# Kernel optimization log

Hardware: AMD Instinct MI355X
Metric: run time of the kernel (lower is better)

## Reference

```python
import jax, jax.numpy as jnp
from jax import lax


D_MODEL = 1024
BATCH = 16
SEQ = 2048
DEPTH = 4
DEC_BATCH = 8
DEC_SEQ = 2048

HEAD_DIM = 64
HGRN_WIDTH = (3 * D_MODEL) // 8
HGRN_HEADS = HGRN_WIDTH // HEAD_DIM
RWKV_WIDTH = (3 * D_MODEL) // 8
RWKV_HEADS = RWKV_WIDTH // HEAD_DIM
CONV_WIDTH = D_MODEL - HGRN_WIDTH - RWKV_WIDTH
DECAY_LORA = 32
ICLR_LORA = 32
GATE_LORA = 64
CONV_KERNEL = 31
CONV_PAD = (CONV_KERNEL - 1) // 2
FFN_HIDDEN = 4 * D_MODEL
CHUNK = 32
LN_EPS = 1e-5
RMS_EPS = 1e-6
GN_EPS = 64e-5
DN_ALPHA = (2 * DEPTH) ** 0.25
DN_BETA = (8 * DEPTH) ** -0.25

N_HGRN_COLS = 5 * HGRN_WIDTH
N_RWKV_COLS = 3 * RWKV_WIDTH + 2 * DECAY_LORA + 2 * ICLR_LORA + GATE_LORA
N_CONV_COLS = 2 * CONV_WIDTH
N_IN = N_HGRN_COLS + N_RWKV_COLS + N_CONV_COLS
IN_SPLITS = (N_HGRN_COLS, N_HGRN_COLS + N_RWKV_COLS)
RWKV_SPLITS = (RWKV_WIDTH, 2 * RWKV_WIDTH, 3 * RWKV_WIDTH,
               3 * RWKV_WIDTH + 2 * DECAY_LORA,
               3 * RWKV_WIDTH + 2 * DECAY_LORA + 2 * ICLR_LORA)


def _layer_norm(x, g, b, eps=LN_EPS):
    xf = x.astype(jnp.float32)
    mu = jnp.mean(xf, -1, keepdims=True)
    var = jnp.mean(jnp.square(xf - mu), -1, keepdims=True)
    return ((xf - mu) * lax.rsqrt(var + eps) * g.astype(jnp.float32) + b.astype(jnp.float32)).astype(x.dtype)


def _fwd_bwd(t2):
    return jnp.stack([t2[0], jnp.flip(t2[1], axis=1)])


def _hgrn2_chunkwise(q, log_f, k, v):
    *lead, L, K = q.shape
    V = v.shape[-1]
    n = L // CHUNK
    def blk(t):
        return t.reshape(*lead, n, CHUNK, t.shape[-1])
    q, log_f, k, v = blk(q), blk(log_f), blk(k), blk(v)
    lam = jnp.cumsum(log_f, axis=-2)
    lam_end = lam[..., -1:, :]
    q_dec = q * jnp.exp(lam)
    k_inv = k * jnp.exp(-lam)
    k_end = k * jnp.exp(lam_end - lam)
    upto_t = jnp.tril(jnp.ones((CHUNK, CHUNK), dtype=bool))
    scores = jnp.where(upto_t, jnp.einsum('...tk,...sk->...ts', q_dec, k_inv), 0.0)
    o_intra = jnp.einsum('...ts,...sv->...tv', scores, v)
    d_state = jnp.einsum('...sk,...sv->...kv', k_end, v)
    block_decay = jnp.exp(lam_end[..., 0, :])

    def step(S, inp):
        dec, dS = inp
        return dec[..., None] * S + dS, S

    s0 = jnp.zeros((*lead, K, V), jnp.float32)
    _, s_in = lax.scan(step, s0, (jnp.moveaxis(block_decay, -2, 0), jnp.moveaxis(d_state, -3, 0)))
    s_in = jnp.moveaxis(s_in, 0, -3)
    o_inter = jnp.einsum('...tk,...kv->...tv', q_dec, s_in)
    return (o_intra + o_inter).reshape(*lead, L, V)


def _hgrn2_mixer(cols, lb, norm_g):
    B, L, _ = cols.shape
    q, f_fw, f_bw, inp, g = jnp.split(cols.astype(jnp.float32), 5, axis=-1)
    lb = lb.astype(jnp.float32)[:, None, None, :]
    f = lb + (1.0 - lb) * jax.nn.sigmoid(jnp.stack([f_fw, f_bw]))

    def heads(t2):
        t2 = _fwd_bwd(t2)
        return t2.reshape(2, B, L, HGRN_HEADS, HEAD_DIM).transpose(0, 1, 3, 2, 4)

    o = _hgrn2_chunkwise(heads(jnp.stack([q, q])), heads(jnp.log(f)), heads(1.0 - f),
                         heads(jnp.stack([inp, inp])))
    o = o[0] + jnp.flip(o[1], axis=2)
    o = o.transpose(0, 2, 1, 3)
    o = o * lax.rsqrt(jnp.mean(jnp.square(o), -1, keepdims=True) + RMS_EPS) \
        * norm_g.astype(jnp.float32).reshape(HGRN_HEADS, HEAD_DIM)
    return o.reshape(B, L, HGRN_WIDTH) * jax.nn.silu(g)


def _rwkv7_step(S, inp):
    r, decay, k, v, kk, a = inp
    sa = jnp.einsum('dbhvk,dbhk->dbhv', S, -kk)
    S = S * decay[..., None, :] + sa[..., None] * (kk * a)[..., None, :] + v[..., None] * k[..., None, :]
    o = jnp.einsum('dbhvk,dbhk->dbhv', S, r)
    return S, o


def _rwkv7_mixer(cols, shift_mu, w0, w_up, a0, a_up, g_up, k_k, k_a, r_k, gn_g, gn_b):
    B, L, _ = cols.shape
    H, K, W = RWKV_HEADS, HEAD_DIM, RWKV_WIDTH
    u = cols.astype(jnp.float32)
    u_prev = jnp.pad(u[:, :-1], ((0, 0), (1, 0), (0, 0)))
    u_next = jnp.pad(u[:, 1:], ((0, 0), (0, 1), (0, 0)))
    u = u + shift_mu[0] * (u_prev - u) + shift_mu[1] * (u_next - u)
    r, k, v, wd, ad, gd = jnp.split(u, list(RWKV_SPLITS), axis=-1)
    wd = jnp.tanh(wd).reshape(B, L, 2, DECAY_LORA)
    ad = ad.reshape(B, L, 2, ICLR_LORA)
    w = -jax.nn.softplus(-(w0[:, None, None, :] + jnp.einsum('bldr,drc->dblc', wd, w_up))) - 0.5
    decay = jnp.exp(-jnp.exp(w.astype(jnp.float32)))
    a = jax.nn.sigmoid((a0[:, None, None, :] + jnp.einsum('bldr,drc->dblc', ad, a_up)).astype(jnp.float32))
    g = jnp.einsum('blr,rc->blc', jax.nn.sigmoid(gd), g_up).astype(jnp.float32)
    kk = (k * k_k).reshape(B, L, H, K)
    kk = (kk / jnp.maximum(jnp.linalg.norm(kk, axis=-1, keepdims=True), 1e-12)).reshape(B, L, W)
    k_dir = (k * (1.0 + (a - 1.0) * k_a)).astype(jnp.float32)

    def seq(t2):
        t2 = _fwd_bwd(t2.astype(jnp.float32))
        return jnp.moveaxis(t2.reshape(2, B, L, H, K), 2, 0)

    def shared(t):
        return seq(jnp.stack([t, t]))

    s0 = jnp.zeros((2, B, H, K, K), jnp.float32)
    _, o = lax.scan(_rwkv7_step, s0, (shared(r), seq(decay), seq(k_dir), shared(v), shared(kk), seq(a)))
    o = jnp.moveaxis(o, 0, 2)
    o = o[0] + jnp.flip(o[1], axis=1)
    mu_o = jnp.mean(o, -1, keepdims=True)
    var_o = jnp.mean(jnp.square(o - mu_o), -1, keepdims=True)
    o = (o - mu_o) * lax.rsqrt(var_o + GN_EPS) * gn_g.reshape(H, K) + gn_b.reshape(H, K)
    rh = r.reshape(B, L, H, K)
    kh = (0.5 * (k_dir[0] + k_dir[1])).reshape(B, L, H, K)
    vh = v.reshape(B, L, H, K)
    bonus = jnp.sum(rh * kh * r_k, -1, keepdims=True) * vh
    return ((o + bonus).reshape(B, L, W) * g).astype(jnp.float32)


def _conv_mixer(cols, conv_w, conv_b, ln_g, ln_b):
    val, gate = jnp.split(cols, 2, axis=-1)
    z = val * jax.nn.sigmoid(gate)
    z = lax.conv_general_dilated(z, conv_w[:, None, :], window_strides=(1,),
                                 padding=[(CONV_PAD, CONV_PAD)],
                                 dimension_numbers=('NWC', 'WIO', 'NWC'),
                                 feature_group_count=CONV_WIDTH) + conv_b
    return jax.nn.silu(_layer_norm(z, ln_g, ln_b))


def _encode(x, ln_in_g, ln_in_b, hgrn_lb_logits, w_in, hgrn_norm_g, rwkv_shift_mu, rwkv_w0,
            rwkv_w_up, rwkv_a0, rwkv_a_up, rwkv_g_up, rwkv_k_k, rwkv_k_a, rwkv_r_k, rwkv_gn_g,
            rwkv_gn_b, conv_w, conv_b, conv_ln_g, conv_ln_b, w_out, ln1_g, ln1_b, w_ffn_up,
            w_ffn_down, ln2_g, ln2_b):
    x = _layer_norm(x, ln_in_g, ln_in_b)
    lb_all = jnp.cumsum(jax.nn.softmax(hgrn_lb_logits.astype(jnp.float32), axis=1), axis=1)[:, :DEPTH]
    for l in range(DEPTH):
        proj = jnp.einsum('bld,dn->bln', x, w_in[l])
        h_cols, r_cols, c_cols = jnp.split(proj, list(IN_SPLITS), axis=-1)
        y_h = _hgrn2_mixer(h_cols, lb_all[:, l], hgrn_norm_g[l]).astype(x.dtype)
        y_r = _rwkv7_mixer(r_cols, rwkv_shift_mu[l], rwkv_w0[l], rwkv_w_up[l], rwkv_a0[l],
                           rwkv_a_up[l], rwkv_g_up[l], rwkv_k_k[l], rwkv_k_a[l], rwkv_r_k[l],
                           rwkv_gn_g[l], rwkv_gn_b[l]).astype(x.dtype)
        y_c = _conv_mixer(c_cols, conv_w[l], conv_b[l], conv_ln_g[l], conv_ln_b[l]).astype(x.dtype)
        mix = jnp.concatenate([y_h, y_r, y_c], axis=-1)
        x = _layer_norm(DN_ALPHA * x + jnp.einsum('bld,de->ble', mix, w_out[l]), ln1_g[l], ln1_b[l])
        hid = jnp.square(jax.nn.relu(jnp.einsum('bld,df->blf', x, w_ffn_up[l])))
        x = _layer_norm(DN_ALPHA * x + jnp.einsum('blf,fd->bld', hid, w_ffn_down[l]), ln2_g[l], ln2_b[l])
    return x


def setup_inputs(seed: int = 0) -> dict:
    key = jax.random.key(seed)
    ks = jax.random.split(key, 32)
    f32 = jnp.float32
    D, W, R, C = D_MODEL, HGRN_WIDTH, RWKV_WIDTH, CONV_WIDTH

    def nrm(k, shape, scale):
        return scale * jax.random.normal(k, shape, f32)

    return {
        'x_prompt': nrm(ks[0], (BATCH, SEQ, D), 1.0),
        'x_sample': nrm(ks[1], (DEC_BATCH, DEC_SEQ, D), 1.0),
        'ln_in_g': 1.0 + nrm(ks[2], (D,), 0.02),
        'ln_in_b': nrm(ks[3], (D,), 0.02),
        'hgrn_lb_logits': nrm(ks[4], (2, DEPTH + 1, W), 0.1),
        'w_in': nrm(ks[5], (DEPTH, D, N_IN), D ** -0.5),
        'hgrn_norm_g': 1.0 + nrm(ks[6], (DEPTH, W), 0.02),
        'rwkv_shift_mu': jax.random.uniform(ks[7], (DEPTH, 2, N_RWKV_COLS), f32, 0.0, 0.5),
        'rwkv_w0': jax.random.uniform(ks[8], (DEPTH, 2, R), f32, -3.0, 1.0),
        'rwkv_w_up': nrm(ks[9], (DEPTH, 2, DECAY_LORA, R), 0.1 * DECAY_LORA ** -0.5),
        'rwkv_a0': nrm(ks[10], (DEPTH, 2, R), 0.5),
        'rwkv_a_up': nrm(ks[11], (DEPTH, 2, ICLR_LORA, R), 0.1 * ICLR_LORA ** -0.5),
        'rwkv_g_up': nrm(ks[12], (DEPTH, GATE_LORA, R), GATE_LORA ** -0.5),
        'rwkv_k_k': 0.85 + nrm(ks[13], (DEPTH, R), 0.05),
        'rwkv_k_a': 1.0 + nrm(ks[14], (DEPTH, R), 0.05),
        'rwkv_r_k': nrm(ks[15], (DEPTH, RWKV_HEADS, HEAD_DIM), 0.1),
        'rwkv_gn_g': 1.0 + nrm(ks[16], (DEPTH, R), 0.02),
        'rwkv_gn_b': nrm(ks[17], (DEPTH, R), 0.02),
        'conv_w': nrm(ks[18], (DEPTH, CONV_KERNEL, C), CONV_KERNEL ** -0.5),
        'conv_b': nrm(ks[19], (DEPTH, C), 0.02),
        'conv_ln_g': 1.0 + nrm(ks[20], (DEPTH, C), 0.02),
        'conv_ln_b': nrm(ks[21], (DEPTH, C), 0.02),
        'w_out': nrm(ks[22], (DEPTH, D, D), DN_BETA * D ** -0.5),
        'ln1_g': 1.0 + nrm(ks[23], (DEPTH, D), 0.02),
        'ln1_b': nrm(ks[24], (DEPTH, D), 0.02),
        'w_ffn_up': nrm(ks[25], (DEPTH, D, FFN_HIDDEN), DN_BETA * D ** -0.5),
        'w_ffn_down': nrm(ks[26], (DEPTH, FFN_HIDDEN, D), DN_BETA * FFN_HIDDEN ** -0.5),
        'ln2_g': 1.0 + nrm(ks[27], (DEPTH, D), 0.02),
        'ln2_b': nrm(ks[28], (DEPTH, D), 0.02),
    }


def reference(x_prompt, x_sample, ln_in_g, ln_in_b, hgrn_lb_logits, w_in, hgrn_norm_g, rwkv_shift_mu,
              rwkv_w0, rwkv_w_up, rwkv_a0, rwkv_a_up, rwkv_g_up, rwkv_k_k, rwkv_k_a, rwkv_r_k,
              rwkv_gn_g, rwkv_gn_b, conv_w, conv_b, conv_ln_g, conv_ln_b, w_out, ln1_g, ln1_b,
# ... rest of the reference not shown
```

## Files before the change

kernel.hip:

```cpp
#include <hip/hip_runtime.h>
#include <hip/hip_cooperative_groups.h>
#include <cstdio>
#include <cstdint>
namespace cg = cooperative_groups;

#define LAS __attribute__((address_space(3)))
typedef unsigned short bf16_t;
typedef short bf16x8 __attribute__((ext_vector_type(8)));
typedef float f32x4 __attribute__((ext_vector_type(4)));
typedef unsigned u32x4 __attribute__((ext_vector_type(4)));
typedef unsigned u32x2 __attribute__((ext_vector_type(2)));

constexpr int D = 1024, SEQL = 2048, NSEQ = 24, MROWS = NSEQ * SEQL, DEPTH = 4, FFN = 4096;
constexpr int NIN = 3776, NINP = 3840, PS = 4096;
constexpr int RW = 384, NRW = 1344;
constexpr int P_YC = 0, P_Q = 256, P_I = 640, P_FF = 1024, P_FB = 1408, P_G = 1792;
constexpr int P_RW = 2176, P_R = P_RW, P_K = P_RW + 384, P_V = P_RW + 768, P_WD = P_RW + 1152, P_AD = P_RW + 1216, P_GD = P_RW + 1280;
constexpr int P_CV = 3520, P_CG = 3776;
constexpr float LN_EPS = 1e-5f, RMS_EPS = 1e-6f, GN_EPS = 64e-5f;
constexpr float DN_ALPHA = 1.681792830507429f;

constexpr size_t OFF_WIN = 0, SZ_WIN = (size_t)NINP * D * 2;
constexpr size_t OFF_WOUT = OFF_WIN + SZ_WIN, SZ_WOUT = (size_t)D * D * 2;
constexpr size_t OFF_WUP = OFF_WOUT + SZ_WOUT, SZ_WUP = (size_t)FFN * D * 2;
constexpr size_t OFF_WDN = OFF_WUP + SZ_WUP, SZ_WDN = (size_t)FFN * D * 2;
constexpr size_t OFF_PROJ = OFF_WDN + SZ_WDN, SZ_PROJ = (size_t)MROWS * PS * 2;
constexpr size_t OFF_T = OFF_PROJ + SZ_PROJ, SZ_T = (size_t)MROWS * D * 2;
constexpr size_t WS_END = OFF_T + SZ_T;
constexpr int LDS_BYTES = 131072;
#define REP_SCAN 1
#define REP_COMB 1
#define REP_GIN 1
#define REP_UP 1
#define REP_SYNC 1
#define GSYNC() do { for (int r_ = 0; r_ < REP_SYNC; ++r_) grid.sync(); } while (0)

struct Params {
    const float* in[29];
    float* out;
    unsigned char* ws;
};

__device__ __forceinline__ float bf2f(bf16_t b) { return __uint_as_float(((unsigned)b) << 16); }
__device__ __forceinline__ unsigned f2bf(float f) { unsigned u = __float_as_uint(f); u += 0x7FFFu + ((u >> 16) & 1u); return u >> 16; }
__device__ __forceinline__ unsigned pk2(float lo, float hi) { return f2bf(lo) | (f2bf(hi) << 16); }
__device__ __forceinline__ float dpp_add(float v, const int ctrl_sel) {
    int r;
    switch (ctrl_sel) {
        case 0: r = __builtin_amdgcn_update_dpp(0, __float_as_int(v), 0xB1, 0xF, 0xF, true); break;
        case 1: r = __builtin_amdgcn_update_dpp(0, __float_as_int(v), 0x4E, 0xF, 0xF, true); break;
        case 2: r = __builtin_amdgcn_update_dpp(0, __float_as_int(v), 0x141, 0xF, 0xF, true); break;
        default: r = __builtin_amdgcn_update_dpp(0, __float_as_int(v), 0x140, 0xF, 0xF, true); break;
    }
    return v + __int_as_float(r);
}
__device__ __forceinline__ float wave_sum(float v) {
    v = dpp_add(v, 0); v = dpp_add(v, 1); v = dpp_add(v, 2); v = dpp_add(v, 3);
    { auto r = __builtin_amdgcn_permlane16_swap(__float_as_uint(v), __float_as_uint(v), false, false); v = __uint_as_float(r[0]) + __uint_as_float(r[1]); }
    { auto r = __builtin_amdgcn_permlane32_swap(__float_as_uint(v), __float_as_uint(v), false, false); v = __uint_as_float(r[0]) + __uint_as_float(r[1]); }
    return v;
}
__device__ __forceinline__ int opaque_tid() { int t = threadIdx.x; asm volatile("" : "+v"(t)); return t; }
__device__ __forceinline__ float sigmoidf_(float x) { return 1.0f / (1.0f + __expf(-x)); }
__device__ __forceinline__ float rdlane(float v, int l) { return __int_as_float(__builtin_amdgcn_readlane(__float_as_int(v), l)); }

namespace pg8 {
constexpr int BM = 256, BK = 64, HALF = 128, HTB = HALF * BK * 2, STAGE_BYTES = 8 * HTB, NXCD = 8, WGM = 8;
__device__ __forceinline__ int lds_byte(int r, int c) { const int st = (r >> 4) * 2 + (c >> 5), rr = r & 15, cc = c & 31, ob = rr * 64 + cc * 2; return st * 1024 + (ob ^ (((ob >> 9) & 1) << 5)); }
__device__ __forceinline__ void stage_rc(int b, int& R, int& C) { const int st = b / 1024, sb = b % 1024, swz = sb ^ (((sb >> 9) & 1) << 5); R = (st >> 1) * 16 + swz / 64; C = (st & 1) * 32 + (swz % 64) / 2; }
__device__ __forceinline__ int perm32(int rho) { const int n = rho >> 4, i = rho & 15; return 8 * (i >> 2) + 4 * n + (i & 3); }
struct Unit { int pm, pn; };
struct Gemm { const bf16_t* A; const bf16_t* Bt; int M, N, K, lda; };
struct StaticOrder {
    int nM, nN, nwg, G, c;
    __device__ void init(int M, int N, int G_, int c_) { nM = M / BM; nN = N / BM; nwg = nM * nN; G = G_; c = c_; }
    __device__ bool next(int i, Unit& u) const {
        const long L = (long)i * G + c; if (L >= nwg) return false;
        int wgid = (int)L; { const int q = nwg / NXCD, r = nwg % NXCD, xcd = wgid % NXCD, off = wgid / NXCD; wgid = (xcd < r ? xcd * (q + 1) : r * (q + 1) + (xcd - r) * q) + off; }
        const int nig = WGM * nN, gid = wgid / nig, fm = gid * WGM, gsz = (nM - fm) < WGM ? (nM - fm) : WGM;
        u.pm = fm + ((wgid % nig) % gsz); u.pn = (wgid % nig) / gsz; return true;
    }
};
__device__ __forceinline__ unsigned cvt_pk_bf16(float lo, float hi) { unsigned r; asm volatile("v_cvt_pk_bf16_f32 %0, %1, %2" : "=v"(r) : "v"(lo), "v"(hi)); return r; }

template <int ACT  > struct EpiBf16 {
    static constexpr bool PERM = true;
    bf16_t* O; int ldc;
    __device__ __forceinline__ void operator()(const f32x4 (&acc)[2][2][4][2], const Unit& u, int wr, int wc, int fr, int fq) const {
        const int row0 = u.pm * BM + wr * 64 + fr; const int col0 = u.pn * BM + wc * 32 + 8 * fq;
#pragma unroll
        for (int ai = 0; ai < 2; ++ai)
#pragma unroll
            for (int m = 0; m < 4; ++m) { bf16_t* rowp = O + (size_t)(row0 + ai * HALF + m * 16) * ldc + col0;
#pragma unroll
                for (int bj = 0; bj < 2; ++bj) { f32x4 v0 = acc[ai][bj][m][0], v1 = acc[ai][bj][m][1];
                    if (ACT == 1) {
#pragma unroll
                        for (int j = 0; j < 4; ++j) { float a = fmaxf(v0[j], 0.f), b = fmaxf(v1[j], 0.f); v0[j] = a * a; v1[j] = b * b; } }
                    u32x4 w; w.x = cvt_pk_bf16(v0[0], v0[1]); w.y = cvt_pk_bf16(v0[2], v0[3]); w.z = cvt_pk_bf16(v1[0], v1[1]); w.w = cvt_pk_bf16(v1[2], v1[3]);
                    *(u32x4*)(rowp + bj * HALF) = w; } }
    }
};
struct EpiResid {
    static constexpr bool PERM = false;
    float* C; int ldc; float alpha;
    __device__ __forceinline__ void operator()(const f32x4 (&acc)[2][2][4][2], const Unit& u, int wr, int wc, int fr, int fq) const {
        const int row0 = u.pm * BM + wr * 64 + fr, col0 = u.pn * BM + wc * 32 + 4 * fq;
#pragma unroll
        for (int ai = 0; ai < 2; ++ai)
#pragma unroll
            for (int m = 0; m < 4; ++m) { float* rowp = C + (size_t)(row0 + ai * HALF + m * 16) * ldc + col0;
                f32x4 old[2][2];
#pragma unroll
                for (int bj = 0; bj < 2; ++bj)
#pragma unroll
                    for (int n = 0; n < 2; ++n) old[bj][n] = *(const f32x4*)(rowp + bj * HALF + n * 16);
#pragma unroll
                for (int bj = 0; bj < 2; ++bj)
#pragma unroll
                    for (int n = 0; n < 2; ++n) *(f32x4*)(rowp + bj * HALF + n * 16) = old[bj][n] * alpha + acc[ai][bj][m][n]; }
    }
};

template <class Epi, class Sched>
__device__ __forceinline__ void gemm_phase(LAS unsigned char* lds, const Gemm g, const Sched& S, const Epi& E) {
    const int tid = opaque_tid(), wid = __builtin_amdgcn_readfirstlane(tid >> 6), lane = tid & 63, wr = wid >> 2, wc = wid & 3, fr = lane & 15, fq = lane >> 4;
    const int K = g.K, nt = K / BK, lda = g.lda;
    unsigned voffA[2], voffB[2];
#pragma unroll
    for (int i = 0; i < 2; ++i) { int R, C; stage_rc(tid * 16 + i * 8192, R, C); const int Rb = Epi::PERM ? ((R & ~31) + perm32(R & 31)) : R;
        voffA[i] = (unsigned)(R * lda + C) * 2u; voffB[i] = (unsigned)(Rb * K + C) * 2u; }
    const size_t kstep = (size_t)(BK * 2);
    const size_t hstepA = (size_t)HALF * lda * 2, hstepB = (size_t)HALF * K * 2;
    const size_t tstepA = 2 * hstepA, tstepB = 2 * hstepB;
    const unsigned ldsw = (unsigned)wid * 1024u;
    const int aoff = lds_byte(wr * 64 + fr, fq * 8), boff = lds_byte(wc * 32 + fr, fq * 8);
#define PG8_SA(b, h) (((b) * 2 + (h)) * HTB)
#define PG8_SB(b, h) ((4 + (b) * 2 + (h)) * HTB)
#define PG8_STAGE(bufoff, gbase, voff) do { _Pragma("unroll") for (int _i = 0; _i < 2; ++_i) \
        __builtin_amdgcn_global_load_lds((const unsigned*)((const char*)(gbase) + (voff)[_i]), (LAS unsigned*)(lds + (bufoff) + ldsw + _i * 8192), 16, 0, 0); } while (0)
#define PG8_LDA(dst, b, h) do { _Pragma("unroll") for (int m = 0; m < 4; ++m) _Pragma("unroll") for (int k = 0; k < 2; ++k) dst[m][k] = *(const LAS bf16x8*)(lds + PG8_SA(b, h) + aoff + m * 2048 + k * 1024); } while (0)
#define PG8_LDB(dst, b, h) do { _Pragma("unroll") for (int n = 0; n < 2; ++n) _Pragma("unroll") for (int k = 0; k < 2; ++k) dst[n][k] = *(const LAS bf16x8*)(lds + PG8_SB(b, h) + boff + n * 2048 + k * 1024); } while (0)
#define PG8_MMA(ai, bj, At, Bt) do { __builtin_amdgcn_s_setprio(1); _Pragma("unroll") for (int m = 0; m < 4; ++m) _Pragma("unroll") for (int n = 0; n < 2; ++n) _Pragma("unroll") for (int k = 0; k < 2; ++k) \
        acc[ai][bj][m][n] = __builtin_amdgcn_mfma_f32_16x16x32_bf16(Bt[n][k], At[m][k], acc[ai][bj][m][n], 0, 0, 0); __builtin_amdgcn_s_setprio(0); } while (0)
#define PG8_WAIT_V(n) asm volatile("s_waitcnt vmcnt(" #n ")" ::: "memory")
#define PG8_WAIT_L(n) asm volatile("s_waitcnt lgkmcnt(" #n ")" ::: "memory")
#define PG8_BAR __builtin_amdgcn_s_barrier()
#define PG8_SCHED __builtin_amdgcn_sched_barrier(0)
    Unit cur, nxt; int ui = 0;
    if (!S.next(0, cur)) return;
    f32x4 acc[2][2][4][2];
#pragma unroll
    for (int a = 0; a < 2; ++a)
#pragma unroll
        for (int b = 0; b < 2; ++b)
#pragma unroll
            for (int m = 0; m < 4; ++m)
#pragma unroll
                for (int n = 0; n < 2; ++n) acc[a][b][m][n] = (f32x4){0.f, 0.f, 0.f, 0.f};
    bf16x8 At[4][2], B0[2][2], B1[2][2];
    const char* cA = (const char*)g.A + (size_t)cur.pm * tstepA; const char* cB = (const char*)g.Bt + (size_t)cur.pn * tstepB;
    PG8_STAGE(PG8_SB(0, 0), cB, voffB); PG8_STAGE(PG8_SA(0, 0), cA, voffA); PG8_STAGE(PG8_SB(0, 1), cB + hstepB, voffB); PG8_STAGE(PG8_SA(0, 1), cA + hstepA, voffA);
    if (wr == 1) PG8_BAR;
    PG8_WAIT_V(4); PG8_BAR;
    PG8_STAGE(PG8_SB(1, 0), cB + kstep, voffB); PG8_STAGE(PG8_SA(1, 0), cA + kstep, voffA); PG8_STAGE(PG8_SB(1, 1), cB + hstepB + kstep, voffB);
    PG8_WAIT_V(6); PG8_BAR;
    for (;;) {
        const bool has_next = S.next(ui + 1, nxt);
        const char* nA = has_next ? (const char*)g.A + (size_t)nxt.pm * tstepA : cA; const char* nB = has_next ? (const char*)g.Bt + (size_t)nxt.pn * tstepB : cB;
        for (int t = 0; t < nt; t += 2) {
            const bool last = (t == nt - 2);
            const char* a1 = cA + (size_t)(t + 1) * kstep;
            const char* a2 = last ? nA : cA + (size_t)(t + 2) * kstep; const char* b2 = last ? nB : cB + (size_t)(t + 2) * kstep;
            const char* a3 = a2 + kstep; const char* b3 = b2 + kstep;
            PG8_LDB(B0, 0, 0); PG8_SCHED; PG8_LDA(At, 0, 0); PG8_STAGE(PG8_SA(1, 1), a1 + hstepA, voffA);
            PG8_WAIT_L(8); PG8_BAR; PG8_WAIT_L(0); PG8_MMA(0, 0, At, B0); PG8_BAR; PG8_SCHED;
            PG8_LDB(B1, 0, 1); PG8_STAGE(PG8_SB(0, 0), b2, voffB);
            PG8_BAR; PG8_WAIT_L(0); PG8_MMA(0, 1, At, B1); PG8_BAR;
            PG8_LDA(At, 0, 1); PG8_STAGE(PG8_SA(0, 0), a2, voffA);
            PG8_BAR; PG8_WAIT_L(0); PG8_MMA(1, 0, At, B0); PG8_BAR; PG8_SCHED;
            PG8_STAGE(PG8_SB(0, 1), b2 + hstepB, voffB);
            PG8_WAIT_V(6); PG8_BAR; PG8_MMA(1, 1, At, B1); PG8_BAR;
            PG8_LDB(B0, 1, 0); PG8_SCHED; PG8_LDA(At, 1, 0); PG8_STAGE(PG8_SA(0, 1), a2 + hstepA, voffA);
            PG8_WAIT_L(8); PG8_BAR; PG8_WAIT_L(0); PG8_MMA(0, 0, At, B0); PG8_BAR; PG8_SCHED;
            PG8_LDB(B1, 1, 1); PG8_STAGE(PG8_SB(1, 0), b3, voffB);
            PG8_BAR; PG8_WAIT_L(0); PG8_MMA(0, 1, At, B1); PG8_BAR;
            PG8_LDA(At, 1, 1); PG8_STAGE(PG8_SA(1, 0), a3, voffA);
            PG8_BAR; PG8_WAIT_L(0); PG8_MMA(1, 0, At, B0); PG8_BAR; PG8_SCHED;
            PG8_STAGE(PG8_SB(1, 1), b3 + hstepB, voffB);
            PG8_WAIT_V(6); PG8_BAR; PG8_MMA(1, 1, At, B1); PG8_BAR;
        }
        E(acc, cur, wr, wc, fr, fq);
        if (!has_next) break;
#pragma unroll
        for (int a = 0; a < 2; ++a)
#pragma unroll
            for (int b = 0; b < 2; ++b)
#pragma unroll
                for (int m = 0; m < 4; ++m)
#pragma unroll
                    for (int n = 0; n < 2; ++n) acc[a][b][m][n] = (f32x4){0.f, 0.f, 0.f, 0.f};
        cur = nxt; cA = nA; cB = nB; ++ui;
    }
    PG8_WAIT_V(0);
    if (wr == 0) PG8_BAR;
    PG8_BAR;
#undef PG8_SA
#undef PG8_SB
#undef PG8_STAGE
#undef PG8_LDA
#undef PG8_LDB
#undef PG8_MMA
#undef PG8_WAIT_V
#undef PG8_WAIT_L
#undef PG8_BAR
#undef PG8_SCHED
}
// ... 220 lines not shown
                o[lane] = f; o[64 + lane] = 1.f - f; o[128 + lane] = qv[i]; o[192 + lane] = ivv[i];
            }
        }
        __syncthreads();
        {
            HG_ISSUE(A, offk, 0); DSR32(ivn, offv, 768);
#pragma unroll 1
            for (int sl = 0; sl < HTC; ++sl) {
                const unsigned bk = offk + sl * 1024, nbk = bk + 1024, nbv = offv + (sl + 1) * 1024;
                LGKM0(); iv = ivn; HG_ISSUE(B, bk, 64); SCHEDB; oacc = (f32x4){0.f, 0.f, 0.f, 0.f}; HG_HALF(A, 0); SCHEDB;
                LGKM0(); HG_ISSUE(A, nbk, 0); DSR32(ivn, nbv, 768); SCHEDB; HG_HALF(B, 1); SCHEDB;
                const float oval = xsum32((oacc.x + oacc.y) + (oacc.z + oacc.w));
                const int s = chunk * HTC + sl, t = cdir ? SEQL - 1 - s : s;
                if (kp == 0) orow[(size_t)t * PS] = (bf16_t)f2bf(oval);
            }
            LGKM0();
        }
        __syncthreads();
    }
}

__device__ __forceinline__ void conv_wg(const Params& p, int l, int first, int stride, LAS unsigned char* lds) {
    const int tid = opaque_tid(), wave = tid >> 6, lane = tid & 63;
    LAS float* z = (LAS float*)lds;
    LAS float* ot = (LAS float*)(lds + 62 * 256 * 4);
    bf16_t* proj = (bf16_t*)(p.ws + OFF_PROJ);
    const int ch = tid & 255, half = tid >> 8;
    float w[31];
#pragma unroll
    for (int j = 0; j < 31; ++j) w[j] = p.in[18][(size_t)(l * 31 + j) * 256 + ch];
    const float cb = p.in[19][l * 256 + ch];
    const f32x4 lg = ((const f32x4*)(p.in[20] + l * 256))[lane], lbv = ((const f32x4*)(p.in[21] + l * 256))[lane];
    for (int tile = first; tile < MROWS / 32; tile += stride) {
        const int row0 = tile * 32, b = row0 / SEQL, t0 = row0 % SEQL;
        for (int r = half; r < 62; r += 2) { const int t = t0 - 15 + r; float zz = 0.f;
            if (t >= 0 && t < SEQL) { const bf16_t* pr = proj + ((size_t)b * SEQL + t) * PS; zz = bf2f(pr[P_CV + ch]) * sigmoidf_(bf2f(pr[P_CG + ch])); }
            z[r * 256 + ch] = zz; }
        __syncthreads();
#pragma unroll 4
        for (int tt = 0; tt < 16; ++tt) { const int tok = half * 16 + tt; float acc = cb;
#pragma unroll
            for (int j = 0; j < 31; ++j) acc += w[j] * z[(tok + j) * 256 + ch];
            ot[tok * 256 + ch] = acc; }
        __syncthreads();
#pragma unroll
        for (int q = 0; q < 4; ++q) { const int tok = wave * 4 + q;
            f32x4 v = *(const LAS f32x4*)(ot + tok * 256 + lane * 4);
            const float mean = wave_sum((v.x + v.y) + (v.z + v.w)) * (1.f / 256.f);
            v = v - mean;
            const float var = wave_sum((v.x * v.x + v.y * v.y) + (v.z * v.z + v.w * v.w)) * (1.f / 256.f);
            const float rstd = rsqrtf(var + LN_EPS);
            f32x4 y = v * rstd * lg + lbv;
            y.x = y.x * sigmoidf_(y.x); y.y = y.y * sigmoidf_(y.y); y.z = y.z * sigmoidf_(y.z); y.w = y.w * sigmoidf_(y.w);
            u32x2 wv; wv.x = pk2(y.x, y.y); wv.y = pk2(y.z, y.w);
            *(u32x2*)(proj + (size_t)(row0 + tok) * PS + P_YC + lane * 4) = wv; }
        __syncthreads();
    }
}

__device__ __forceinline__ void combine_phase(const Params& p, int l, int widx, int nw, LAS unsigned char* lds) {
    const int tid = opaque_tid(), lane = tid & 63;
    bf16_t* proj = (bf16_t*)(p.ws + OFF_PROJ);
    const bf16_t* o_r = (const bf16_t*)(p.ws + OFF_T);
    LAS unsigned* WA = (LAS unsigned*)lds;
    LAS unsigned* WG = (LAS unsigned*)(lds + 49152);
    {
        const float* aup = p.in[11] + (size_t)(l * 2 * 32) * RW; const float* gup = p.in[12] + (size_t)(l * 64) * RW;
        for (int i = tid; i < 2 * 32 * 3 * 64; i += 512) { const int ln = i & 63, hp = (i >> 6) % 3, dr = i / 192; const float* s = aup + (size_t)dr * RW + (2 * hp) * 64 + ln; WA[i] = pk2(s[0], s[64]); }
        for (int i = tid; i < 64 * 3 * 64; i += 512) { const int ln = i & 63, hp = (i >> 6) % 3, r = i / 192; const float* s = gup + (size_t)r * RW + (2 * hp) * 64 + ln; WG[i] = pk2(s[0], s[64]); }
    }
    __syncthreads();
    const float* mu0 = p.in[7] + (size_t)(l * 2 + 0) * NRW; const float* mu1 = mu0 + NRW;
    const float mad0 = mu0[1216 + lane], mad1 = mu1[1216 + lane], mgd0 = mu0[1280 + lane], mgd1 = mu1[1280 + lane];
    for (int g4 = widx; g4 < MROWS / 2; g4 += nw) {
        const int row0 = g4 * 2;
        float adv[2], sgv[2];
#pragma unroll
        for (int tt = 0; tt < 2; ++tt) { const int row = row0 + tt, t = row % SEQL; const bf16_t* pr = proj + (size_t)row * PS;
            const bool hp = t > 0, hn = t < SEQL - 1; const bf16_t* pp = hp ? pr - PS : pr; const bf16_t* pn = hn ? pr + PS : pr; const float fp = hp ? 1.f : 0.f, fn = hn ? 1.f : 0.f;
            const float ac = bf2f(pr[P_AD + lane]), ap = fp * bf2f(pp[P_AD + lane]), an = fn * bf2f(pn[P_AD + lane]);
            const float gc = bf2f(pr[P_GD + lane]), gp = fp * bf2f(pp[P_GD + lane]), gn = fn * bf2f(pn[P_GD + lane]);
            adv[tt] = ac + mad0 * (ap - ac) + mad1 * (an - ac);
            sgv[tt] = sigmoidf_(gc + mgd0 * (gp - gc) + mgd1 * (gn - gc)); }
        float A0[2][6], A1[2][6], G[2][6];
#pragma unroll
        for (int tt = 0; tt < 2; ++tt)
#pragma unroll
            for (int h = 0; h < 6; ++h) { A0[tt][h] = 0.f; A1[tt][h] = 0.f; G[tt][h] = 0.f; }
#pragma unroll 4
        for (int r = 0; r < 32; ++r) {
            float w0[6], w1[6];
#pragma unroll
            for (int hp = 0; hp < 3; ++hp) { const unsigned u0 = WA[(r * 3 + hp) * 64 + lane], u1 = WA[((32 + r) * 3 + hp) * 64 + lane];
                w0[2 * hp] = __uint_as_float(u0 << 16); w0[2 * hp + 1] = __uint_as_float(u0 & 0xffff0000u); w1[2 * hp] = __uint_as_float(u1 << 16); w1[2 * hp + 1] = __uint_as_float(u1 & 0xffff0000u); }
#pragma unroll
            for (int tt = 0; tt < 2; ++tt) { const float s0 = rdlane(adv[tt], r), s1 = rdlane(adv[tt], 32 + r);
#pragma unroll
                for (int h = 0; h < 6; ++h) { A0[tt][h] += s0 * w0[h]; A1[tt][h] += s1 * w1[h]; } }
        }
#pragma unroll 4
        for (int r = 0; r < 64; ++r) {
            float wg[6];
#pragma unroll
            for (int hp = 0; hp < 3; ++hp) { const unsigned u = WG[(r * 3 + hp) * 64 + lane]; wg[2 * hp] = __uint_as_float(u << 16); wg[2 * hp + 1] = __uint_as_float(u & 0xffff0000u); }
#pragma unroll
            for (int tt = 0; tt < 2; ++tt) { const float s = rdlane(sgv[tt], r);
#pragma unroll
                for (int h = 0; h < 6; ++h) G[tt][h] += s * wg[h]; }
        }
#pragma unroll
        for (int h = 0; h < 6; ++h) {
            const int c = h * 64 + lane;
            const float a00 = p.in[10][(l * 2 + 0) * RW + c], a01 = p.in[10][(l * 2 + 1) * RW + c], kac = p.in[14][l * RW + c];
            const float rk = p.in[15][(l * 6 + h) * 64 + lane], gng = p.in[16][l * RW + c], gnb = p.in[17][l * RW + c], ng = p.in[6][l * RW + c];
            const float mr0 = mu0[c], mr1 = mu1[c], mk0 = mu0[384 + c], mk1 = mu1[384 + c], mv0 = mu0[768 + c], mv1 = mu1[768 + c];
#pragma unroll
            for (int tt = 0; tt < 2; ++tt) { const int row = row0 + tt, t = row % SEQL; bf16_t* pr = proj + (size_t)row * PS;
                const bool hp = t > 0, hn = t < SEQL - 1; const bf16_t* pp = hp ? pr - PS : pr; const bf16_t* pn = hn ? pr + PS : pr; const float fp = hp ? 1.f : 0.f, fn = hn ? 1.f : 0.f;
                const float rc = bf2f(pr[P_R + c]), rp = fp * bf2f(pp[P_R + c]), rn = fn * bf2f(pn[P_R + c]);
                const float kc = bf2f(pr[P_K + c]), kp = fp * bf2f(pp[P_K + c]), kn = fn * bf2f(pn[P_K + c]);
                const float vc = bf2f(pr[P_V + c]), vp = fp * bf2f(pp[P_V + c]), vn = fn * bf2f(pn[P_V + c]);
                const float rs = rc + mr0 * (rp - rc) + mr1 * (rn - rc);
                const float ks = kc + mk0 * (kp - kc) + mk1 * (kn - kc);
                const float vs = vc + mv0 * (vp - vc) + mv1 * (vn - vc);
                const float a0 = sigmoidf_(a00 + A0[tt][h]), a1 = sigmoidf_(a01 + A1[tt][h]);
                const float kh = ks * (1.f + (0.5f * (a0 + a1) - 1.f) * kac);
                const float bsum = wave_sum(rs * kh * rk);
                const float o = bf2f(o_r[(size_t)row * RW + c]) + bf2f(o_r[((size_t)MROWS + row) * RW + c]);
                const float mean = wave_sum(o) * (1.f / 64.f); const float dlt = o - mean;
                const float var = wave_sum(dlt * dlt) * (1.f / 64.f);
                const float on = dlt * rsqrtf(var + GN_EPS) * gng + gnb;
                const float yr = (on + bsum * vs) * G[tt][h];
                const float oh = bf2f(pr[P_FF + c]) + bf2f(pr[P_FB + c]);
                const float ms = wave_sum(oh * oh) * (1.f / 64.f);
                const float gh = bf2f(pr[P_G + c]);
                const float yh = oh * rsqrtf(ms + RMS_EPS) * ng * (gh * sigmoidf_(gh));
                pr[P_I + c] = (bf16_t)f2bf(yr);
                pr[P_Q + c] = (bf16_t)f2bf(yh);
            }
        }
    }
}

__global__ void __launch_bounds__(512, 2) fwd_mega(Params p) {
    extern __shared__ __attribute__((aligned(16))) unsigned char smem_raw[];
    LAS unsigned char* lds = (LAS unsigned char*)smem_raw;
    cg::grid_group grid = cg::this_grid();
    const int tid = threadIdx.x, wave = tid >> 6, lane = tid & 63;
    const int G = gridDim.x, bid = blockIdx.x;
    const int widx = bid * 8 + wave, nw = G * 8;
    bf16_t* win_t = (bf16_t*)(p.ws + OFF_WIN); bf16_t* wout_t = (bf16_t*)(p.ws + OFF_WOUT); bf16_t* wup_t = (bf16_t*)(p.ws + OFF_WUP); bf16_t* wdn_t = (bf16_t*)(p.ws + OFF_WDN);
    bf16_t* proj = (bf16_t*)(p.ws + OFF_PROJ); bf16_t* xb = (bf16_t*)(p.ws + OFF_T); bf16_t* hid = proj;
    float* x = p.out;

    convert_weights(p, 0, lds, widx, nw);
    for (int row = widx; row < MROWS; row += nw) {
        const float* src = row < 16 * SEQL ? p.in[0] + (size_t)row * D : p.in[1] + (size_t)(row - 16 * SEQL) * D;
        ln_row(src, x + (size_t)row * D, xb + (size_t)row * D, p.in[2], p.in[3], lane);
    }
    GSYNC();
    for (int l = 0; l < DEPTH; ++l) {
        {
            pg8::Gemm g{xb, win_t, MROWS, NINP, D, D}; pg8::StaticOrder S; S.init(MROWS, NINP, G, bid);
            pg8::EpiBf16<0> E{proj + 256, PS};
            for (int rep = 0; rep < REP_GIN; ++rep) pg8::gemm_phase(lds, g, S, E);
        }
        GSYNC();
        for (int rep = 0; rep < REP_SCAN; ++rep) {
            if (bid < 144) rwkv_scan_wg(p, l, bid, lds);
            else if (bid < 216) { if (rep == 0) hgrn_scan_wg(p, l, bid - 144, lds); }
            else { }
        }
        GSYNC();
        conv_wg(p, l, bid, G, lds);
        for (int rep = 0; rep < REP_COMB; ++rep) combine_phase(p, l, widx, nw, lds);
        GSYNC();
        {
            pg8::Gemm g{proj, wout_t, MROWS, D, D, PS}; pg8::StaticOrder S; S.init(MROWS, D, G, bid);
            pg8::EpiResid E{x, D, DN_ALPHA};
            pg8::gemm_phase(lds, g, S, E);
        }
        GSYNC();
        for (int row = widx; row < MROWS; row += nw)
            ln_row(x + (size_t)row * D, x + (size_t)row * D, xb + (size_t)row * D, p.in[23] + l * D, p.in[24] + l * D, lane);
        GSYNC();
        for (int third = 0; third < 3; ++third) {
            constexpr int MT = MROWS / 3;
            {   pg8::Gemm g{xb + (size_t)third * MT * D, wup_t, MT, FFN, D, D}; pg8::StaticOrder S; S.init(MT, FFN, G, bid);
                pg8::EpiBf16<1> E{hid, FFN};
                for (int rep = 0; rep < REP_UP; ++rep) pg8::gemm_phase(lds, g, S, E); }
            GSYNC();
            {   pg8::Gemm g{hid, wdn_t, MT, D, FFN, FFN}; pg8::StaticOrder S; S.init(MT, D, G, bid);
                pg8::EpiResid E{x + (size_t)third * MT * D, D, DN_ALPHA};
                pg8::gemm_phase(lds, g, S, E); }
            GSYNC();
        }
        if (l + 1 < DEPTH) convert_weights(p, l + 1, lds, widx, nw);
        for (int row = widx; row < MROWS; row += nw)
            ln_row(x + (size_t)row * D, x + (size_t)row * D, xb + (size_t)row * D, p.in[27] + l * D, p.in[28] + l * D, lane);
        GSYNC();
    }
}

extern "C" void kernel_launch(void* const* d_in, const int* in_sizes, int n_in, void* d_out, int out_size, void* d_ws, size_t ws_size, hipStream_t stream) {
    static int grid = 0;
    if (grid == 0) {
        if (n_in != 29 || out_size != MROWS * D || ws_size < WS_END) { fprintf(stderr, "kernel_launch: unexpected shapes (n_in %d out %d ws %zu need %zu)\n", n_in, out_size, ws_size, (size_t)WS_END); grid = -1; return; }
        int dev = 0, cus = 0, per_cu = 0;
        hipGetDevice(&dev);
        hipDeviceGetAttribute(&cus, hipDeviceAttributeMultiprocessorCount, dev);
        if (hipFuncSetAttribute((const void*)fwd_mega, hipFuncAttributeMaxDynamicSharedMemorySize, LDS_BYTES) != hipSuccess) { fprintf(stderr, "kernel_launch: hipFuncSetAttribute failed\n"); grid = -1; return; }
        hipOccupancyMaxActiveBlocksPerMultiprocessor(&per_cu, (const void*)fwd_mega, 512, LDS_BYTES);
        (void)hipGetLastError();
        if (per_cu < 1) per_cu = 1;
        grid = cus;
        if (grid != 256) fprintf(stderr, "kernel_launch: note: %d CUs\n", grid);
    }
    if (grid < 0) return;
    Params p{};
    for (int i = 0; i < 29; ++i) p.in[i] = (const float*)d_in[i];
    p.out = (float*)d_out; p.ws = (unsigned char*)d_ws;
    void* args[] = {&p};
    hipError_t e = hipLaunchCooperativeKernel((const void*)fwd_mega, dim3(grid), dim3(512), args, LDS_BYTES, stream);
    if (e != hipSuccess) fprintf(stderr, "cooperative launch failed: %s (grid %d)\n", hipGetErrorString(e), grid);
}
```

Before: 15.62 ms.

## Replace cooperative grid.sync with hierarchical per-XCD atomic barrier

Replaces the cooperative-groups grid barrier used between phases with a custom two-level barrier. Blocks first arrive on a per-XCD counter, then one leader per XCD arrives on a top-level counter. Spinning with sleep and a timeout escape is meant to cut cross-die atomic contention and barrier latency. The cost is a memset of the barrier area per launch, extra LDS, and correctness risk from hand-rolled fences and the timeout path.

```diff
diff --git a/kernel.hip b/kernel.hip
--- a/kernel.hip
+++ b/kernel.hip
@@ -26,14 +26,15 @@
 constexpr size_t OFF_WDN = OFF_WUP + SZ_WUP, SZ_WDN = (size_t)FFN * D * 2;
 constexpr size_t OFF_PROJ = OFF_WDN + SZ_WDN, SZ_PROJ = (size_t)MROWS * PS * 2;
 constexpr size_t OFF_T = OFF_PROJ + SZ_PROJ, SZ_T = (size_t)MROWS * D * 2;
-constexpr size_t WS_END = OFF_T + SZ_T;
-constexpr int LDS_BYTES = 131072;
+constexpr size_t OFF_BAR = OFF_T + SZ_T, SZ_BAR = 3456 * 4;
+constexpr size_t WS_END = OFF_BAR + SZ_BAR;
+constexpr int LDS_BYTES = 131072 + 16;
 #define REP_SCAN 1
 #define REP_COMB 1
 #define REP_GIN 1
 #define REP_UP 1
 #define REP_SYNC 1
-#define GSYNC() do { for (int r_ = 0; r_ < REP_SYNC; ++r_) grid.sync(); } while (0)
+#define GSYNC() do { for (int r_ = 0; r_ < REP_SYNC; ++r_) xcd_barrier(xbar); } while (0)
 
 struct Params {
     const float* in[29];
@@ -63,6 +64,67 @@
 __device__ __forceinline__ int opaque_tid() { int t = threadIdx.x; asm volatile("" : "+v"(t)); return t; }
 __device__ __forceinline__ float sigmoidf_(float x) { return 1.0f / (1.0f + __expf(-x)); }
 __device__ __forceinline__ float rdlane(float v, int l) { return __int_as_float(__builtin_amdgcn_readlane(__float_as_int(v), l)); }
+
+#define XB_TMO      128
+#define XB_XCNT(j)  (256  + 64 * (j))
+#define XB_XSUB(j)  (1280 + 64 * (j))
+#define XB_XGEN(j)  (2304 + 64 * (j))
+#define XB_TOP      3328
+#define XB_TOPGEN   3392
+#define XCD_BAR_WORDS 3456
+#define XB_SPIN_CAP (1u << 22)
+__device__ __forceinline__ unsigned xb_ld(unsigned* p)              { return __hip_atomic_load(p, __ATOMIC_RELAXED, __HIP_MEMORY_SCOPE_AGENT); }
+__device__ __forceinline__ unsigned xb_add(unsigned* p, unsigned v) { return __hip_atomic_fetch_add(p, v, __ATOMIC_RELAXED, __HIP_MEMORY_SCOPE_AGENT); }
+__device__ __forceinline__ unsigned xb_xcc_id() { return (unsigned)__builtin_amdgcn_s_getreg((3 << 11) | 20) & 0xFu; }
+#define XB_SPIN(cond, bar) do { unsigned _sp = 0; while (cond) { __builtin_amdgcn_s_sleep(1); \
+    if ((++_sp & 255u) == 0u) { if (xb_ld(&(bar)[XB_TMO])) break; if (_sp > XB_SPIN_CAP) { atomicAdd(&(bar)[XB_TMO], 1u); break; } } } } while (0)
+struct XcdBarrier { unsigned* bar; unsigned x; volatile LAS unsigned* st; };
+__device__ __forceinline__ XcdBarrier xcd_barrier_post(unsigned* bar, volatile LAS unsigned* st) {
+    XcdBarrier b; b.bar = bar; b.x = xb_xcc_id(); b.st = st;
+    if (threadIdx.x == 0) (void)xb_add(&bar[XB_XCNT(b.x)], 1u);
+    return b;
+}
+__device__ __forceinline__ void xcd_barrier_complete(unsigned* bar, unsigned x, unsigned& nloc, unsigned& nx) {
+    const unsigned G = gridDim.x * gridDim.y * gridDim.z;
+    unsigned sum, cnt, mine, sp = 0u;
+    for (;;) {
+        sum = 0u; cnt = 0u; mine = 0u;
+#pragma unroll
+        for (unsigned j = 0; j < 16; ++j) { const unsigned c = xb_ld(&bar[XB_XCNT(j)]); sum += c; cnt += (c > 0u) ? 1u : 0u; mine = (j == x) ? c : mine; }
+        if (sum == G) break;
+        __builtin_amdgcn_s_sleep(1);
+        if ((++sp & 255u) == 0u) { if (xb_ld(&bar[XB_TMO])) break; if (sp > XB_SPIN_CAP) { atomicAdd(&bar[XB_TMO], 1u); break; } }
+    }
+    nloc = mine > 0u ? mine : 1u; nx = cnt > 0u ? cnt : 1u;
+}
+__device__ __forceinline__ void xcd_barrier(const XcdBarrier& b) {
+    asm volatile("s_waitcnt vmcnt(0)" ::: "memory");
+    __syncthreads();
+    if (threadIdx.x == 0) {
+        unsigned* bar = b.bar;
+        __builtin_amdgcn_s_waitcnt(0);
+        unsigned nloc = b.st[0], nx = b.st[1];
+        if (nloc == 0u) { xcd_barrier_complete(bar, b.x, nloc, nx); b.st[0] = nloc; b.st[1] = nx; }
+        const unsigned old = xb_add(&bar[XB_XSUB(b.x)], 1u);
+        const unsigned gen = old / nloc;
+        if (old + 1u == (gen + 1u) * nloc) {
+            __builtin_amdgcn_fence(__ATOMIC_RELEASE, "agent");
+            asm volatile("s_waitcnt vmcnt(0)" ::: "memory");
+            const unsigned og = xb_add(&bar[XB_TOP], 1u);
+            const unsigned tg = og / nx;
+            if (og + 1u == (tg + 1u) * nx) xb_add(&bar[XB_TOPGEN], 1u);
+            else XB_SPIN(xb_ld(&bar[XB_TOPGEN]) == tg, bar);
+            __builtin_amdgcn_fence(__ATOMIC_ACQUIRE, "agent");
+            xb_add(&bar[XB_XGEN(b.x)], 1u);
+            asm volatile("s_waitcnt vmcnt(0)" ::: "memory");
+        } else {
+            XB_SPIN(xb_ld(&bar[XB_XGEN(b.x)]) == gen, bar);
+            __builtin_amdgcn_fence(__ATOMIC_ACQUIRE, "agent");
+            asm volatile("s_waitcnt vmcnt(0)" ::: "memory");
+        }
+    }
+    __syncthreads();
+}
 
 namespace pg8 {
 constexpr int BM = 256, BK = 64, HALF = 128, HTB = HALF * BK * 2, STAGE_BYTES = 8 * HTB, NXCD = 8, WGM = 8;
@@ -589,13 +651,17 @@
     bf16_t* win_t = (bf16_t*)(p.ws + OFF_WIN); bf16_t* wout_t = (bf16_t*)(p.ws + OFF_WOUT); bf16_t* wup_t = (bf16_t*)(p.ws + OFF_WUP); bf16_t* wdn_t = (bf16_t*)(p.ws + OFF_WDN);
     bf16_t* proj = (bf16_t*)(p.ws + OFF_PROJ); bf16_t* xb = (bf16_t*)(p.ws + OFF_T); bf16_t* hid = proj;
     float* x = p.out;
+    volatile LAS unsigned* xst = (volatile LAS unsigned*)(lds + 131072);
+    if (tid == 0) { xst[0] = 0u; xst[1] = 0u; xst[2] = 0u; xst[3] = 0u; }
+    __syncthreads();
+    XcdBarrier xbar = xcd_barrier_post((unsigned*)(p.ws + OFF_BAR), xst);
 
     convert_weights(p, 0, lds, widx, nw);
     for (int row = widx; row < MROWS; row += nw) {
         const float* src = row < 16 * SEQL ? p.in[0] + (size_t)row * D : p.in[1] + (size_t)(row - 16 * SEQL) * D;
         ln_row(src, x + (size_t)row * D, xb + (size_t)row * D, p.in[2], p.in[3], lane);
     }
-    GSYNC();
+    grid.sync();
     for (int l = 0; l < DEPTH; ++l) {
         {
             pg8::Gemm g{xb, win_t, MROWS, NINP, D, D}; pg8::StaticOrder S; S.init(MROWS, NINP, G, bid);
@@ -654,6 +720,7 @@
         if (grid != 256) fprintf(stderr, "kernel_launch: note: %d CUs\n", grid);
     }
     if (grid < 0) return;
+    if (hipMemsetAsync((char*)d_ws + OFF_BAR, 0, SZ_BAR, stream) != hipSuccess) { fprintf(stderr, "kernel_launch: memset failed\n"); return; }
     Params p{};
     for (int i = 0; i < 29; ++i) p.in[i] = (const float*)d_in[i];
     p.out = (float*)d_out; p.ws = (unsigned char*)d_ws;
```

Result: faster. 14.77 ms (-5.5%).
